# Kernel tuning notes

Hardware: AMD Instinct MI355X
Metric: run time of the kernel (lower is better)

The kernel has to match this reference:

```python
import math
import numpy as np
import jax
import jax.numpy as jnp
from jax import lax

D_MODEL = 1024
BATCH = 2
SEQ = 16384
DEPTH = 2

GRID_W = 64
CTX_LEN = 256
N_MIXERS = 4
GROUP_WIDTH = D_MODEL // N_MIXERS
MIX_WIDTH = N_MIXERS * GROUP_WIDTH
HEAD_DIM = 64
D_FF = 4 * D_MODEL
EPS = 1e-6
NEG_INF = -1e30
ROPE_BASE = 10000.0

DA_HEADS = GROUP_WIDTH // HEAD_DIM
DA_QK_DIM = HEAD_DIM // 2
DA_V_DIM = HEAD_DIM
DA_Q_BLOCK = 128
HG_HEADS = 4
HG_DK = GROUP_WIDTH // HG_HEADS
HG_DV = GROUP_WIDTH // HG_HEADS
HG_CHUNK = 64
NA_HEADS = GROUP_WIDTH // HEAD_DIM
NA_KH = 8
NA_KW = 16
NA_Q_BLOCK_W = 16
NA_BAND_W = 2 * NA_KW
SW_HEADS = GROUP_WIDTH // HEAD_DIM
SW_KV_HEADS = 2
SW_GROUPS = SW_HEADS // SW_KV_HEADS
SW_WINDOW = 128
SW_BLOCK = 128

IN_SIZES = (GROUP_WIDTH, GROUP_WIDTH, GROUP_WIDTH,
            GROUP_WIDTH, GROUP_WIDTH, GROUP_WIDTH, GROUP_WIDTH, GROUP_WIDTH,
            GROUP_WIDTH, GROUP_WIDTH, GROUP_WIDTH,
            SW_HEADS * HEAD_DIM, SW_KV_HEADS * HEAD_DIM, SW_KV_HEADS * HEAD_DIM)
IN_COLS = sum(IN_SIZES)


def rmsnorm(x, g):
    xf = x.astype(jnp.float32)
    y = xf * lax.rsqrt(jnp.mean(xf * xf, axis=-1, keepdims=True) + EPS)
    return (y * g.astype(jnp.float32)).astype(x.dtype)


def split_heads(x, n_heads, head_dim):
    b, s, _ = x.shape
    return x.reshape(b, s, n_heads, head_dim).transpose(0, 2, 1, 3)


def merge_heads(x):
    b, n, s, d = x.shape
    return x.transpose(0, 2, 1, 3).reshape(b, s, n * d)


def split_cols(p):
    idx = np.cumsum(IN_SIZES)[:-1].tolist()
    return jnp.split(p, idx, axis=-1)


def axial_rope_tables(n_tokens, rot_dim, dtype):
    t = jnp.arange(n_tokens, dtype=jnp.int32)
    row = (t // GRID_W).astype(jnp.float32)
    col = (t % GRID_W).astype(jnp.float32)
    axis_dim = rot_dim // 2
    inv_freq = ROPE_BASE ** (-jnp.arange(0, axis_dim, 2, dtype=jnp.float32) / axis_dim)
    ang_r = row[:, None] * inv_freq
    ang_c = col[:, None] * inv_freq
    return tuple(a.astype(dtype) for a in (jnp.cos(ang_r), jnp.sin(ang_r), jnp.cos(ang_c), jnp.sin(ang_c)))


def rotate(x, cos, sin):
    x1, x2 = jnp.split(x, 2, axis=-1)
    return jnp.concatenate([x1 * cos - x2 * sin, x1 * sin + x2 * cos], axis=-1)


def apply_axial_rope(x, tables):
    cos_r, sin_r, cos_c, sin_c = tables
    x_row, x_col = jnp.split(x, 2, axis=-1)
    return jnp.concatenate([rotate(x_row, cos_r, sin_r), rotate(x_col, cos_c, sin_c)], axis=-1)


def adaln_params(cond, w_mod, b_mod):
    return jnp.split(jax.nn.silu(cond) @ w_mod + b_mod, 6, axis=-1)


def modulate(x, g, shift, scale):
    return rmsnorm(x, g) * (1.0 + scale) + shift


def squared_relu_mlp(h, w1, w2):
    return jnp.square(jax.nn.relu(h @ w1)) @ w2


def diff_attention(lat, ctx, q_gain, k_gain, lam_vecs, sub_gain, lam_init, rope_tabs, need_ctx):
    q_l, k_l, v_l = lat
    q_c, k_c, v_c = ctx

    def qk(x, gain, rope):
        b, s, _ = x.shape
        x = rmsnorm(split_heads(x, 2 * DA_HEADS, DA_QK_DIM), gain)
        if rope:
            x = apply_axial_rope(x, rope_tabs)
        return x.reshape(b, DA_HEADS, 2, s, DA_QK_DIM)

    ql, kl = qk(q_l, q_gain, True), qk(k_l, k_gain, True)
    kc = qk(k_c, k_gain, False)
    vl, vc = split_heads(v_l, DA_HEADS, DA_V_DIM), split_heads(v_c, DA_HEADS, DA_V_DIM)
    k_all = jnp.concatenate([kc, kl], axis=3)
    v_all = jnp.concatenate([vc, vl], axis=2)
    lv = lam_vecs.astype(jnp.float32)
    lam = jnp.exp(jnp.sum(lv[0] * lv[1])) - jnp.exp(jnp.sum(lv[2] * lv[3])) + lam_init
    scale = DA_QK_DIM ** -0.5

    def attend(q, k, v):
        s = jnp.einsum('bhmqd,bhmkd->bhmqk', q, k).astype(jnp.float32) * scale
        a = jax.nn.softmax(s, axis=-1)
        a = a[:, :, 0] - lam * a[:, :, 1]
        return jnp.einsum('bhqk,bhkd->bhqd', a.astype(v.dtype), v)

    def finish(o):
        return merge_heads(rmsnorm(o, sub_gain) * (1.0 - lam_init))

    b, _, _, s, _ = ql.shape
    nb = s // DA_Q_BLOCK
    qb = ql.reshape(b, DA_HEADS, 2, nb, DA_Q_BLOCK, DA_QK_DIM).transpose(3, 0, 1, 2, 4, 5)
    o = lax.map(lambda q_blk: attend(q_blk, k_all, v_all), qb)
    o = o.transpose(1, 2, 0, 3, 4).reshape(b, DA_HEADS, s, DA_V_DIM)
    out_c = finish(attend(qk(q_c, q_gain, False), kc, vc)) if need_ctx else None
    return finish(o), out_c


def hgrn2_chunk_scan(q, k, v, log_f, state0, need_out):
    b, h, t, _ = q.shape
    dv = v.shape[-1]
    n = t // HG_CHUNK

    def chunks(a):
        return a.astype(jnp.float32).reshape(b, h, n, HG_CHUNK, a.shape[-1]).transpose(2, 0, 1, 3, 4)

    lower = jnp.tril(jnp.ones((HG_CHUNK, HG_CHUNK), dtype=bool))[:, :, None]

    def step(state, inp):
        qc, kc, vc, gc = inp
        cum = jnp.cumsum(gc, axis=2)
        last = cum[:, :, -1]
        new_state = jnp.exp(last)[..., None] * state + jnp.einsum(
            'bhsk,bhsv->bhkv', kc * jnp.exp(last[:, :, None] - cum), vc)
        if not need_out:
            return new_state, None
        o_inter = jnp.einsum('bhtk,bhkv->bhtv', qc * jnp.exp(cum), state)
        rel = jnp.where(lower, cum[:, :, :, None, :] - cum[:, :, None, :, :], -jnp.inf)
        scores = jnp.einsum('bhtk,bhsk,bhtsk->bhts', qc, kc, jnp.exp(rel))
        o_intra = jnp.einsum('bhts,bhsv->bhtv', scores, vc)
        return new_state, o_inter + o_intra

    state, out = lax.scan(step, state0.astype(jnp.float32),
                          (chunks(q), chunks(k), chunks(v), chunks(log_f)))
    if need_out:
        out = out.transpose(1, 2, 0, 3, 4).reshape(b, h, t, dv).astype(v.dtype)
    return out, state


def hgrn2_mixer(lat, ctx, lower_bound, out_gain, need_ctx):
    def prep(parts):
        q, i, g, f_fw, f_bw = parts
        dirs = []
        for f, lb in ((f_fw, lower_bound[0]), (f_bw, lower_bound[1])):
            f = lb + (1.0 - lb) * jax.nn.sigmoid(f.astype(jnp.float32))
            dirs.append((split_heads(jnp.log(f), HG_HEADS, HG_DK), split_heads(1.0 - f, HG_HEADS, HG_DK)))
        return split_heads(q, HG_HEADS, HG_DK), split_heads(i, HG_HEADS, HG_DV), g, dirs

    ql, vl, gl, dirs_l = prep(lat)
    qc, vc, gc, dirs_c = prep(ctx)
    b = ql.shape[0]
    zero_state = jnp.zeros((b, HG_HEADS, HG_DK, HG_DV), jnp.float32)
    out_l, out_c = 0.0, 0.0
    for d, flip in enumerate((False, True)):
        rev = (lambda a: jnp.flip(a, axis=2)) if flip else (lambda a: a)
        logf_c, k_c = dirs_c[d]
        logf_l, k_l = dirs_l[d]
        o_c, s_c = hgrn2_chunk_scan(rev(qc), rev(k_c), rev(vc), rev(logf_c), zero_state, need_ctx)
        o_l, _ = hgrn2_chunk_scan(rev(ql), rev(k_l), rev(vl), rev(logf_l), s_c, True)
        out_l = out_l + rev(o_l)
        if need_ctx:
            out_c = out_c + rev(o_c)

    def finish(o, g):
        return merge_heads(rmsnorm(o, out_gain)) * jax.nn.silu(g)

    return finish(out_l, gl), (finish(out_c, gc) if need_ctx else None)


def neighbourhood_attention(lat, ctx, q_gain, k_gain, rpb, need_ctx):
    q_l, k_l, v_l = lat
    q_c, k_c, v_c = ctx
    ql = rmsnorm(split_heads(q_l, NA_HEADS, HEAD_DIM), q_gain)
    kl = rmsnorm(split_heads(k_l, NA_HEADS, HEAD_DIM), k_gain)
    vl = split_heads(v_l, NA_HEADS, HEAD_DIM)
    kc = rmsnorm(split_heads(k_c, NA_HEADS, HEAD_DIM), k_gain)
    vc = split_heads(v_c, NA_HEADS, HEAD_DIM)
    b, h, s, d = ql.shape
    rows = s // GRID_W
    kh = min(NA_KH, rows)
    ncb = GRID_W // NA_Q_BLOCK_W
    scale = d ** -0.5
    q_cols = (jnp.arange(ncb) * NA_Q_BLOCK_W)[:, None] + jnp.arange(NA_Q_BLOCK_W)
    win_start = jnp.clip(q_cols - NA_KW // 2, 0, GRID_W - NA_KW)
    band_start = jnp.clip(jnp.arange(ncb) * NA_Q_BLOCK_W - NA_KW // 2, 0, GRID_W - NA_BAND_W)
    key_cols = band_start[:, None] + jnp.arange(NA_BAND_W)
    kcol = key_cols[:, None, :]
    col_valid = (kcol >= win_start[..., None]) & (kcol < win_start[..., None] + NA_KW)
    dj = jnp.clip(kcol - q_cols[..., None], -(NA_KW - 1), NA_KW - 1) + (NA_KW - 1)
    rpb_cols = rpb.astype(jnp.float32)[:, :, dj]
    row_start = jnp.clip(jnp.arange(rows) - NA_KH // 2, 0, rows - kh)
    kl_g = kl.reshape(b, h, rows, GRID_W, d)
    vl_g = vl.reshape(b, h, rows, GRID_W, d)
    q_rows = ql.reshape(b, h, rows, ncb, NA_Q_BLOCK_W, d).transpose(2, 0, 1, 3, 4, 5)
    n_lat = kh * NA_BAND_W

    def one_row(args):
        r, rs, q = args
        k_band = lax.dynamic_slice_in_dim(kl_g, rs, kh, axis=2)[:, :, :, key_cols]
        v_band = lax.dynamic_slice_in_dim(vl_g, rs, kh, axis=2)[:, :, :, key_cols]
        s_lat = jnp.einsum('bhcqd,bhrckd->bhcqrk', q, k_band).astype(jnp.float32) * scale
        di = rs + jnp.arange(kh) - r + (NA_KH - 1)
        bias = rpb_cols[:, di].transpose(0, 2, 3, 1, 4)
        s_lat = jnp.where(col_valid[:, :, None, :], s_lat + bias, NEG_INF)
        s_ctx = jnp.einsum('bhcqd,bhkd->bhcqk', q, kc).astype(jnp.float32) * scale
        a = jax.nn.softmax(jnp.concatenate(
            [s_lat.reshape(b, h, ncb, NA_Q_BLOCK_W, n_lat), s_ctx], axis=-1), axis=-1).astype(q.dtype)
        a_lat = a[..., :n_lat].reshape(b, h, ncb, NA_Q_BLOCK_W, kh, NA_BAND_W)
        return (jnp.einsum('bhcqrk,bhrckd->bhcqd', a_lat, v_band)
                + jnp.einsum('bhcqk,bhkd->bhcqd', a[..., n_lat:], vc))

    o = lax.map(one_row, (jnp.arange(rows), row_start, q_rows))
    o = o.transpose(1, 2, 0, 3, 4, 5).reshape(b, h, s, d)
    out_c = None
    if need_ctx:
        qc = rmsnorm(split_heads(q_c, NA_HEADS, HEAD_DIM), q_gain)
        sc = jnp.einsum('bhqd,bhkd->bhqk', qc, kc).astype(jnp.float32) * scale
        out_c = merge_heads(jnp.einsum('bhqk,bhkd->bhqd', jax.nn.softmax(sc, axis=-1).astype(vc.dtype), vc))
    return merge_heads(o), out_c


def softmax_with_sink(scores, sink_b):
    sink_col = jnp.broadcast_to(sink_b, scores.shape[:-1] + (1,))
# ... rest of the reference not shown
```

## Files before the change

### kernel.hip

```cpp
#include <hip/hip_runtime.h>
#include <hip/hip_cooperative_groups.h>
#include <cstdio>
#include <cstdint>
namespace cg = cooperative_groups;

#ifndef MULTI_LAUNCH
#define MULTI_LAUNCH 0
#endif

#define DI __device__ __forceinline__
typedef unsigned short bf16_t;
typedef short bf16x8 __attribute__((ext_vector_type(8)));
typedef float f32x16 __attribute__((ext_vector_type(16)));
typedef float f32x4 __attribute__((ext_vector_type(4)));
typedef float f32x2 __attribute__((ext_vector_type(2)));
typedef unsigned u32x4 __attribute__((ext_vector_type(4)));
typedef unsigned u32x2 __attribute__((ext_vector_type(2)));
typedef __bf16 bf16x2_t __attribute__((ext_vector_type(2)));

constexpr int SEQ = 16384, CTX = 256, DM = 1024, TL = 32768, TC = 512, TA = 33280, NP = 3328, DFF = 4096, UA = 16640;
constexpr int NCHUNK = 260;
constexpr float EPS = 1e-6f, LOG2E = 1.4426950408889634f;
constexpr int SMEM_BYTES = 73728;
constexpr int LDS_STRIDE = 144;
// ... 69 lines not shown
        sc[i] = v / (1.f + expf(-v));
      }
      __syncthreads();
      const int kg = tid >> 6, j = tid & 63;
      float a0 = 0.f, a1 = 0.f, a2 = 0.f;
      const float* wp = p.w_mod + ((size_t)l * 1024 + kg * 256) * 6144 + col0 + j;
#pragma unroll 8
      for (int k = 0; k < 256; ++k) {
        const float w = wp[(size_t)k * 6144];
        a0 += sc[kg * 256 + k] * w; a1 += sc[1024 + kg * 256 + k] * w; a2 += sc[2048 + kg * 256 + k] * w;
      }
      red[(kg * 3 + 0) * 64 + j] = a0; red[(kg * 3 + 1) * 64 + j] = a1; red[(kg * 3 + 2) * 64 + j] = a2;
      __syncthreads();
      if (tid < 192) {
        const int cond = tid >> 6, jj = tid & 63;
        float s = p.b_mod[l * 6144 + col0 + jj];
#pragma unroll
        for (int g = 0; g < 4; ++g) s += red[(g * 3 + cond) * 64 + jj];
        p.mod[(l * 3 + cond) * 6144 + col0 + jj] = s;
      }
    } else {
      int idx = it - n_mod;
      const int l = idx / per_layer; idx -= l * per_layer;
      const float* src; bf16_t* dst; int K, N;
      if (idx < t_in) { src = p.w_in + (size_t)l * 1024 * NP; dst = p.WinT + (size_t)l * NP * 1024; K = 1024; N = NP; }
      else if (idx < t_in + t_out) { idx -= t_in; src = p.w_out + (size_t)l * 1024 * 1024; dst = p.WoutT + (size_t)l * 1024 * 1024; K = 1024; N = 1024; }
      else if (idx < t_in + t_out + t_f1) { idx -= t_in + t_out; src = p.w_ff1 + (size_t)l * 1024 * DFF; dst = p.W1T + (size_t)l * DFF * 1024; K = 1024; N = DFF; }
      else { idx -= t_in + t_out + t_f1; src = p.w_ff2 + (size_t)l * DFF * 1024; dst = p.W2T + (size_t)l * 1024 * DFF; K = DFF; N = 1024; }
      const int ntn = N >> 6, kt = idx / ntn, nt = idx % ntn, k0 = kt * 64, n0 = nt * 64;
#pragma unroll
      for (int i = 0; i < 4; ++i) {
        const int r = (tid >> 4) + 16 * i, c4 = (tid & 15) * 4;
        const f32x4 v = *(const f32x4*)(src + (size_t)(k0 + r) * N + n0 + c4);
        fs[r * 65 + c4] = v[0]; fs[r * 65 + c4 + 1] = v[1]; fs[r * 65 + c4 + 2] = v[2]; fs[r * 65 + c4 + 3] = v[3];
      }
      __syncthreads();
      const int n = tid >> 2, kq = (tid & 3) * 16;
      u32x4 w0, w1;
#pragma unroll
      for (int i = 0; i < 4; ++i) {
        w0[i] = pk2(fs[(kq + 2 * i) * 65 + n], fs[(kq + 2 * i + 1) * 65 + n]);
        w1[i] = pk2(fs[(kq + 8 + 2 * i) * 65 + n], fs[(kq + 8 + 2 * i + 1) * 65 + n]);
      }
      bf16_t* dp = dst + (size_t)(n0 + n) * K + k0 + kq;
      *(u32x4*)dp = w0; *(u32x4*)(dp + 8) = w1;
    }
    __syncthreads();
  }
}

DI void norm_phase(const float* lat, const float* ctxp, int nrows, const float* g, const float* modl, int shift_off, int scale_off,
                   bf16_t* H, int bid, int nb) {
  const int wave = ltid() >> 6, lane = ltid() & 63;
  for (int r4 = bid; r4 < nrows / 4; r4 += nb) {
    const int row = r4 * 4 + wave;
    const float* src = row < TL ? lat + (size_t)row * DM : ctxp + (size_t)(row - TL) * DM;
    const int mi = row < TL ? (row >> 14) : 2;
    const float* sh = modl + mi * 6144 + shift_off;
    const float* sc = modl + mi * 6144 + scale_off;
    f32x4 v[4]; float ss = 0.f;
#pragma unroll
    for (int i = 0; i < 4; ++i) { v[i] = *(const f32x4*)(src + lane * 4 + 256 * i); ss += v[i][0] * v[i][0] + v[i][1] * v[i][1] + v[i][2] * v[i][2] + v[i][3] * v[i][3]; }
    ss = wave_sum(ss);
    const float rs = rsqrtf(ss * (1.f / 1024.f) + EPS);
#pragma unroll
    for (int i = 0; i < 4; ++i) {
      const int col = lane * 4 + 256 * i;
      const f32x4 gg = *(const f32x4*)(g + col), s4 = *(const f32x4*)(sc + col), h4 = *(const f32x4*)(sh + col);
      float y[4];
#pragma unroll
      for (int j = 0; j < 4; ++j) y[j] = (v[i][j] * rs * gg[j]) * (1.f + s4[j]) + h4[j];
      u32x2 w; w[0] = pk2(y[0], y[1]); w[1] = pk2(y[2], y[3]);
      *(u32x2*)(H + (size_t)row * DM + col) = w;
    }
  }
}

struct EpiBf16 {
  static constexpr bool kBf16 = true;
  DI static float act(float v) { return v; }
  bf16_t* O; int ldc;
  DI void operator()(int m, int n, f32x4 v) const {
    u32x2 w; w[0] = pk2(v[0], v[1]); w[1] = pk2(v[2], v[3]);
    *(u32x2*)(O + (size_t)m * ldc + n) = w;
  }
};
struct EpiRelu2 {
  static constexpr bool kBf16 = true;
  DI static float act(float v) { const float t = fmaxf(v, 0.f); return t * t; }
  bf16_t* O; int ldc;
  DI void operator()(int m, int n, f32x4 v) const {
    float y[4];
#pragma unroll
    for (int j = 0; j < 4; ++j) { const float t = fmaxf(v[j], 0.f); y[j] = t * t; }
    u32x2 w; w[0] = pk2(y[0], y[1]); w[1] = pk2(y[2], y[3]);
    *(u32x2*)(O + (size_t)m * ldc + n) = w;
  }
};
struct EpiResid {
  static constexpr bool kBf16 = false;
  const float* sl; const float* sc; float* dl; float* dc; const float* gate; int row0;
  DI void operator()(int m, int n, f32x4 v) const {
    const int row = m + row0;
    const float* s = row < TL ? sl + (size_t)row * DM : sc + (size_t)(row - TL) * DM;
    float* d = row < TL ? dl + (size_t)row * DM : dc + (size_t)(row - TL) * DM;
    const int mi = row < TL ? (row >> 14) : 2;
    const f32x4 g = *(const f32x4*)(gate + mi * 6144 + n);
    const f32x4 r = *(const f32x4*)(s + n);
    f32x4 o;
#pragma unroll
    for (int j = 0; j < 4; ++j) o[j] = r[j] + g[j] * v[j];
    *(f32x4*)(d + n) = o;
  }
};

template <class Epi>
DI void gemm_phase(const bf16_t* A, const bf16_t* Bt, int mtiles, int ntiles, int K, const Epi& epi, unsigned char* smem, int bid, int nb) {
  const int tid = ltid(), lane = tid & 63, wave = tid >> 6;
  const int wm = wave & 1, wn = wave >> 1, l31 = lane & 31, hh = lane >> 5;
  unsigned char* As0 = smem;
  unsigned char* Bs0 = smem + 2 * 128 * LDS_STRIDE;
  const int nk = K >> 6;
  const int ldrow = tid >> 3, ldcol = (tid & 7) * 8;
  const int total = mtiles * ntiles;
  const int xper = (nb >> 3) > 0 ? (nb >> 3) : 1;
  const int xcd = nb >= 8 ? (bid & 7) : 0, xj = nb >= 8 ? (bid >> 3) : bid, xstep = nb >= 8 ? 8 : 1;
// ... 262 lines not shown
      const float y1 = v[32 + i], y2 = v[48 + i];
      v[32 + i] = y1 * cc - y2 * sc; v[48 + i] = y1 * sc + y2 * cc;
    }
  }
  const float qs = isq ? (0.125f * LOG2E) : 1.f;
#pragma unroll
  for (int i = 0; i < 8; ++i) {
    u32x4 w;
#pragma unroll
    for (int q = 0; q < 4; ++q) w[q] = pk2(v[8 * i + 2 * q] * qs, v[8 * i + 2 * q + 1] * qs);
    *(u32x4*)(ptr + 8 * i) = w;
  }
}

DI void vt_item(const Params& p, int it, unsigned char* smem) {
  const int tid = ltid();
  const int hv = it % 10, ug = (it / 10) % NCHUNK, b = it / (10 * NCHUNK);
  int vcol; bf16_t* dst;
  if (hv < 4) { vcol = 512 + 64 * hv; dst = p.VtA + (size_t)(b * 4 + hv) * 64 * UA; }
  else if (hv < 8) { vcol = 2560 + 64 * (hv - 4); dst = p.VtC + (size_t)(b * 4 + hv - 4) * 64 * UA; }
  else { vcol = 3200 + 64 * (hv - 8); dst = p.VtD + (size_t)(b * 2 + hv - 8) * 64 * UA; }
  const int u0 = ug * 64;
  bf16_t* tile = (bf16_t*)smem;
  {
    const int tk = tid >> 2, seg = (tid & 3) * 16;
    const int row = rowOfU(b, u0 + tk);
    const bf16_t* src = p.P + (size_t)row * NP + vcol + seg;
    const u32x4 w0 = *(const u32x4*)src, w1 = *(const u32x4*)(src + 8);
    unsigned* tp = (unsigned*)(tile + tk * 66 + seg);
#pragma unroll
    for (int q = 0; q < 4; ++q) { tp[q] = w0[q]; tp[4 + q] = w1[q]; }
  }
  __syncthreads();
  {
    const int dv = tid >> 2, tq = (tid & 3) * 16;
    u32x4 w0, w1;
#pragma unroll
    for (int q = 0; q < 4; ++q) {
      w0[q] = (unsigned)tile[(tq + 2 * q) * 66 + dv] | ((unsigned)tile[(tq + 2 * q + 1) * 66 + dv] << 16);
      w1[q] = (unsigned)tile[(tq + 8 + 2 * q) * 66 + dv] | ((unsigned)tile[(tq + 8 + 2 * q + 1) * 66 + dv] << 16);
    }
    bf16_t* dp = dst + (size_t)dv * UA + u0 + tq;
    *(u32x4*)dp = w0; *(u32x4*)(dp + 8) = w1;
  }
  __syncthreads();
}

DI int hg_row(int b, int d, int n, int pp) {
  if (n < 4) { const int c = d ? 255 - (64 * n + pp) : 64 * n + pp; return TL + b * CTX + c; }
  const int t = d ? SEQ - 1 - (64 * (n - 4) + pp) : 64 * (n - 4) + pp;
  return b * SEQ + t;
}

DI void prefix64(float* cumT, float* psum, int tid, float (&c)[16]) {
  const int k = tid & 63, qd = tid >> 6;
  float* row = cumT + k * 68 + 16 * qd;
#pragma unroll
  for (int i4 = 0; i4 < 4; ++i4) { const f32x4 t = *(const f32x4*)(row + 4 * i4); c[4 * i4] = t[0]; c[4 * i4 + 1] = t[1]; c[4 * i4 + 2] = t[2]; c[4 * i4 + 3] = t[3]; }
#pragma unroll
  for (int i = 1; i < 16; ++i) c[i] += c[i - 1];
  psum[qd * 64 + k] = c[15];
  __syncthreads();
  float off = 0.f;
#pragma unroll
  for (int q = 0; q < 3; ++q) off += (q < qd) ? psum[q * 64 + k] : 0.f;
#pragma unroll
  for (int i = 0; i < 16; ++i) c[i] += off;
#pragma unroll
  for (int i4 = 0; i4 < 4; ++i4) { f32x4 t = {c[4 * i4], c[4 * i4 + 1], c[4 * i4 + 2], c[4 * i4 + 3]}; *(f32x4*)(row + 4 * i4) = t; }
}

DI void hgsum_item(const Params& p, int layer, int it, unsigned char* smem) {
  const int tid = ltid();
  const int n = it % NCHUNK, chain = it / NCHUNK, d = chain & 1, hh = (chain >> 1) & 3, b = chain >> 3;
  float* cumT = (float*)smem;
  float* wk = cumT + 64 * 68;
  float* vv = wk + 64 * 64;
  float* psum = vv + 64 * 64;
  const int pp = tid >> 2, kq = (tid & 3) * 16;
  {
    const int row = hg_row(b, d, n, pp);
    const bf16_t* pr = p.P + (size_t)row * NP;
    const bf16_t* fp = pr + 1536 + d * 256 + hh * 64 + kq;
    const bf16_t* vp = pr + 1024 + hh * 64 + kq;
    const u32x4 f0 = *(const u32x4*)fp, f1 = *(const u32x4*)(fp + 8), v0 = *(const u32x4*)vp, v1 = *(const u32x4*)(vp + 8);
    float fx[16], vx[16];
#pragma unroll
    for (int q = 0; q < 4; ++q) { fx[2 * q] = bf_lo(f0[q]); fx[2 * q + 1] = bf_hi(f0[q]); fx[8 + 2 * q] = bf_lo(f1[q]); fx[8 + 2 * q + 1] = bf_hi(f1[q]);
                                  vx[2 * q] = bf_lo(v0[q]); vx[2 * q + 1] = bf_hi(v0[q]); vx[8 + 2 * q] = bf_lo(v1[q]); vx[8 + 2 * q + 1] = bf_hi(v1[q]); }
#pragma unroll
    for (int j = 0; j < 16; ++j) {
      const float lb = hg_lb(p, layer, d, hh * 64 + kq + j);
      const float sg = 1.f / (1.f + expf(-fx[j]));
      const float f = lb + (1.f - lb) * sg;
      cumT[(kq + j) * 68 + pp] = logf(f) * LOG2E;
      wk[pp * 64 + kq + j] = 1.f - f;
      vv[pp * 64 + kq + j] = vx[j];
    }
  }
  __syncthreads();
  { float c[16]; prefix64(cumT, psum, tid, c); }
  __syncthreads();
#pragma unroll
  for (int j = 0; j < 16; ++j) {
    const int k = kq + j;
    wk[pp * 64 + k] *= fexp2(cumT[k * 68 + 63] - cumT[k * 68 + pp]);
  }
  __syncthreads();
  {
    const int kg = tid >> 6, v = tid & 63;
    float acc[16];
#pragma unroll
    for (int j = 0; j < 16; ++j) acc[j] = 0.f;
    for (int q = 0; q < 64; ++q) {
      const float vq = vv[q * 64 + v];
#pragma unroll
      for (int j4 = 0; j4 < 4; ++j4) {
        const f32x4 w4 = *(const f32x4*)(wk + q * 64 + kg * 16 + 4 * j4);
#pragma unroll
        for (int a = 0; a < 4; ++a) acc[4 * j4 + a] += w4[a] * vq;
      }
    }
    float* L = p.HL + ((size_t)(chain * NCHUNK + n)) * 4096;
#pragma unroll
    for (int j = 0; j < 16; ++j) L[(kg * 16 + j) * 64 + v] = acc[j];
    if (tid < 64) p.Hdec[(chain * NCHUNK + n) * 64 + tid] = fexp2(cumT[tid * 68 + 63]);
  }
  __syncthreads();
}

DI void prep_phase(const Params& p, int layer, unsigned char* smem, int bid, int nb) {
  constexpr int n_hg = 16 * NCHUNK;
  constexpr int n_vt = 2 * NCHUNK * 10;
  constexpr int n_p32 = TA * 16 / 256;
  constexpr int n_p64 = TA * 14 / 256;
  constexpr int total = n_hg + n_vt + n_p32 + n_p64;
  for (int it = bid; it < total; it += nb) {
    if (it < n_hg) hgsum_item(p, layer, it, smem);
    else if (it < n_hg + n_vt) vt_item(p, it - n_hg, smem);
    else if (it < n_hg + n_vt + n_p32) prep32_item(p, layer, it - n_hg - n_vt);
    else prep64_item(p, layer, it - n_hg - n_vt - n_p32);
  }
}

DI void scan_item(const Params& p, int it) {
  const int chain = it >> 4, e = (it & 15) * 256 + ltid(), k = e >> 6;
  float* L = p.HL + (size_t)chain * NCHUNK * 4096 + e;
  const float* dc = p.Hdec + chain * NCHUNK * 64 + k;
  float S = 0.f;
  for (int n0 = 0; n0 < NCHUNK; n0 += 10) {
    float l[10], dd[10];
#pragma unroll
    for (int j = 0; j < 10; ++j) { l[j] = L[(size_t)(n0 + j) * 4096]; dd[j] = dc[(n0 + j) * 64]; }
#pragma unroll
    for (int j = 0; j < 10; ++j) { L[(size_t)(n0 + j) * 4096] = S; S = dd[j] * S + l[j]; }
  }
}

DI void attnA_block(const Params& p, int layer, unsigned char* smem, int b, int h, int qrow_blk, int ubeg, int uend) {
  const int tid = ltid512(), wave = tid >> 6;
  const int lane = tid & 63, qi = lane & 31, hh = lane >> 5;
  const int qrow0 = qrow_blk + wave * 32;
  const int pr = (qi & 19) | ((qi & 4) << 1) | ((qi & 8) >> 1);
  const float lam_init = layer == 0 ? 0.2f : 0.35550906759096f;
  float gq = lane < 32 ? fabsf(p.da_q_gain[layer * 32 + lane]) : 0.f, gk = lane < 32 ? fabsf(p.da_k_gain[layer * 32 + lane]) : 0.f;
  gq = wave_max(gq); gk = wave_max(gk);
  const float negM2 = -(0.17677669529663687f * LOG2E * 32.f * 1.02f) * gq * gk;
  float la = 0.f, lb_ = 0.f;
  if (lane < 32) { const float* lv = p.da_lambda + layer * 128; la = lv[lane] * lv[32 + lane]; lb_ = lv[64 + lane] * lv[96 + lane]; }
  la = wave_sum(la); lb_ = wave_sum(lb_);
  const float lam = expf(la) - expf(lb_) + lam_init;

  const bf16_t* qp = p.P + (size_t)(qrow0 + qi) * NP + h * 64 + 8 * hh;
  bf16x8 qf[2][2];
#pragma unroll
  for (int m = 0; m < 2; ++m)
#pragma unroll
    for (int ks = 0; ks < 2; ++ks) qf[m][ks] = *(const bf16x8*)(qp + m * 32 + ks * 16);
  f32x16 o[2][2];
#pragma unroll
  for (int m = 0; m < 2; ++m)
#pragma unroll
    for (int dh = 0; dh < 2; ++dh)
#pragma unroll
      for (int i = 0; i < 16; ++i) o[m][dh][i] = 0.f;
  float ls[2] = {0.f, 0.f};
  constexpr int VSTR = 272, KBYTES = 128 * LDS_STRIDE, STG = KBYTES + 64 * VSTR;
  const int krow = tid >> 3, kch = tid & 7;
  const int vrow = tid >> 4, vch = tid & 15;
  const bf16_t* kg = p.P + 256 + h * 64 + kch * 8;
  const bf16_t* vg = p.VtA + ((size_t)((b * 4 + h) * 64 + vrow)) * UA + vch * 8;
  u32x4 rk0, rk1, rv0, rv1;
  rk0 = *(const u32x4*)(kg + (size_t)rowOfU(b, ubeg + krow) * NP);
  rk1 = *(const u32x4*)(kg + (size_t)rowOfU(b, ubeg + krow + 64) * NP);
  rv0 = *(const u32x4*)(vg + ubeg);
  rv1 = *(const u32x4*)(vg + (size_t)32 * UA + ubeg);
  __syncthreads();
  asm volatile("" :: "v"(qf[0][0]), "v"(qf[0][1]), "v"(qf[1][0]), "v"(qf[1][1]));
  {
    unsigned char* Ks = smem; unsigned char* Vs = smem + KBYTES;
    *(u32x4*)(Ks + krow * LDS_STRIDE + kch * 16) = rk0; *(u32x4*)(Ks + (krow + 64) * LDS_STRIDE + kch * 16) = rk1;
    *(u32x4*)(Vs + vrow * VSTR + vch * 16) = rv0; *(u32x4*)(Vs + (vrow + 32) * VSTR + vch * 16) = rv1;
  }
  __syncthreads();
  int buf = 0;
  for (int u0 = ubeg; u0 < uend; u0 += 128) {
    const int un = u0 + 128 < uend ? u0 + 128 : ubeg;
    rk0 = *(const u32x4*)(kg + (size_t)rowOfU(b, un + krow) * NP);
// ... 178 lines not shown
  if (!isC) l += fexp2(p.sw_sink[layer * 4 + hq] * LOG2E + negM2);
  const float il = 1.f / l;
  bf16_t* op = p.MO + (size_t)(qrow0 + qi) * DM + (isC ? 512 : 768) + hq * 64;
#pragma unroll
  for (int dh = 0; dh < 2; ++dh)
#pragma unroll
    for (int g = 0; g < 4; ++g) {
      const int dv = 32 * dh + 8 * g + 4 * hh;
      u32x2 w;
      w[0] = pk2(o[dh][4 * g] * il, o[dh][4 * g + 1] * il);
      w[1] = pk2(o[dh][4 * g + 2] * il, o[dh][4 * g + 3] * il);
      *(u32x2*)(op + dv) = w;
    }
}

DI void mix_phase(const Params& p, int layer, unsigned char* smem, unsigned char* smem_all, int bid, int nb, int rrank) {
  const int wave = ltid() >> 6;
  const int n_scan = 256, n_lat = 1024, n_ctx = layer == 0 ? 16 : 0;
  const int e0 = n_scan, e1 = e0 + n_lat, e2 = e1 + n_ctx, e3 = e2 + n_lat, e4 = e3 + n_lat, e5 = e4 + n_ctx, e6 = e5 + n_ctx;
  {
    const int rnb_ = nb >> 1, per_r = (rnb_ >> 3) > 0 ? (rnb_ >> 3) : 1;
    const int bh = rrank / per_r, jj = rrank - bh * per_r;
    if (bh < 8)
      for (int qb = jj; qb < 64; qb += per_r) attnA_block(p, layer, smem_all, bh >> 2, bh & 3, (bh >> 2) * SEQ + qb * 256, 0, UA);
    if (layer == 0)
      for (int j = rrank; j < 8; j += rnb_) attnA_block(p, layer, smem_all, j >> 2, j & 3, TL + (j >> 2) * CTX, 0, CTX);
    __syncthreads();
  }
  float* rpb_lds = (float*)smem;
  for (int i = ltid(); i < 4 * 465; i += 256) rpb_lds[i] = p.na_rpb[layer * 4 * 465 + i] * LOG2E;
  __syncthreads();
  for (int it = 2 * rrank + (bid & 1); it < e6; it += nb) {
    if (it < e0) scan_item(p, it);
    else if (it < e1) {
    } else if (it < e2) {
    } else if (it < e3) {
      const int j = it - e2, qb = j & 127, hq = (j >> 7) & 3, b = j >> 9;
      const int t0 = qb * 128 + wave * 32;
      attn64_wave<1>(p, layer, b, hq, b * SEQ + t0, t0, rpb_lds, smem + 8192 + wave * W64_BYTES);
    } else if (it < e4) {
      const int j = it - e3, qb = j & 127, hq = (j >> 7) & 3, b = j >> 9;
      const int t0 = qb * 128 + wave * 32;
      attn64_wave<0>(p, layer, b, hq, b * SEQ + t0, t0, rpb_lds, smem + 8192 + wave * W64_BYTES);
    } else if (it < e5) {
      const int j = it - e4, qb = j & 1, hq = (j >> 1) & 3, b = j >> 3;
      attn64_wave<3>(p, layer, b, hq, TL + b * CTX + qb * 128 + wave * 32, 0, rpb_lds, smem + 8192 + wave * W64_BYTES);
    } else {
      const int j = it - e5, qb = j & 1, hq = (j >> 1) & 3, b = j >> 3;
      attn64_wave<2>(p, layer, b, hq, TL + b * CTX + qb * 128 + wave * 32, 0, rpb_lds, smem + 8192 + wave * W64_BYTES);
    }
  }
}

template <int D>
DI void hgrn_dir(const Params& p, int layer, unsigned char* smem, int b, int hh, int n, float (&o)[16]) {
  const int tid = ltid();
  const int chain = (b * 4 + hh) * 2 + D;
  float* cumT = (float*)smem;
  float* qT = cumT + 64 * 68;
  float* kT = qT + 64 * 68;
  float* vv = kT + 64 * 68;
  float* psum = vv + 64 * 64;
  float kreg[16], qreg[16];
  {
    const int pp = tid >> 2, kq = (tid & 3) * 16;
    const int row = hg_row(b, D, n, pp);
    const bf16_t* pr = p.P + (size_t)row * NP;
    const bf16_t* qp = pr + 768 + hh * 64 + kq;
    const bf16_t* fp = pr + 1536 + D * 256 + hh * 64 + kq;
    const bf16_t* vp = pr + 1024 + hh * 64 + kq;
    const u32x4 q0 = *(const u32x4*)qp, q1 = *(const u32x4*)(qp + 8), f0 = *(const u32x4*)fp, f1 = *(const u32x4*)(fp + 8),
                v0 = *(const u32x4*)vp, v1 = *(const u32x4*)(vp + 8);
    float qx[16], fx[16], vx[16];
#pragma unroll
    for (int q = 0; q < 4; ++q) {
      qx[2 * q] = bf_lo(q0[q]); qx[2 * q + 1] = bf_hi(q0[q]); qx[8 + 2 * q] = bf_lo(q1[q]); qx[8 + 2 * q + 1] = bf_hi(q1[q]);
      fx[2 * q] = bf_lo(f0[q]); fx[2 * q + 1] = bf_hi(f0[q]); fx[8 + 2 * q] = bf_lo(f1[q]); fx[8 + 2 * q + 1] = bf_hi(f1[q]);
      vx[2 * q] = bf_lo(v0[q]); vx[2 * q + 1] = bf_hi(v0[q]); vx[8 + 2 * q] = bf_lo(v1[q]); vx[8 + 2 * q + 1] = bf_hi(v1[q]);
    }
#pragma unroll
    for (int j = 0; j < 16; ++j) {
      const float lb = hg_lb(p, layer, D, hh * 64 + kq + j);
      const float sg = 1.f / (1.f + expf(-fx[j]));
      const float f = lb + (1.f - lb) * sg;
      cumT[(kq + j) * 68 + pp] = logf(f) * LOG2E;
      qT[(kq + j) * 68 + pp] = qx[j];
      qreg[j] = qx[j];
      kreg[j] = 1.f - f;
      vv[pp * 64 + kq + j] = vx[j];
    }
    const float* Sg = p.HL + ((size_t)(chain * NCHUNK + n)) * 4096 + tid * 16;
#pragma unroll
    for (int i = 0; i < 4; ++i) *(f32x4*)(kT + tid * 16 + 4 * i) = *(const f32x4*)(Sg + 4 * i);
  }
  __syncthreads();
  {
    float c[16];
    prefix64(cumT, psum, tid, c);
    float* qrow = qT + (tid & 63) * 68 + 16 * (tid >> 6);
#pragma unroll
    for (int i4 = 0; i4 < 4; ++i4) {
      f32x4 t = *(const f32x4*)(qrow + 4 * i4);
#pragma unroll
      for (int a = 0; a < 4; ++a) t[a] *= fexp2(c[4 * i4 + a]);
      *(f32x4*)(qrow + 4 * i4) = t;
    }
  }
  __syncthreads();
  const int tg = tid >> 6, v = tid & 63, tgp = D ? 3 - tg : tg;
  {
#pragma unroll 2
    for (int k = 0; k < 64; ++k) {
      const float Sv = kT[k * 64 + v];
#pragma unroll
      for (int j4 = 0; j4 < 4; ++j4) {
        const f32x4 q4 = *(const f32x4*)(qT + k * 68 + 16 * tgp + 4 * j4);
#pragma unroll
        for (int a = 0; a < 4; ++a) { const int j = 4 * j4 + a; o[D ? 15 - j : j] += q4[a] * Sv; }
      }
    }
  }
  __syncthreads();
  {
    const int pp = tid >> 2, kq = (tid & 3) * 16;
#pragma unroll
    for (int j = 0; j < 16; ++j) { kT[(kq + j) * 68 + pp] = kreg[j]; qT[(kq + j) * 68 + pp] = qreg[j]; }
  }
  __syncthreads();
  const int bt = tid >> 4, bs = tid & 15;
  float sc[4][4];
#pragma unroll
  for (int a = 0; a < 4; ++a)
#pragma unroll
    for (int c = 0; c < 4; ++c) sc[a][c] = 0.f;
  if (bs <= bt) {
    for (int k = 0; k < 64; ++k) {
      const f32x4 ct = *(const f32x4*)(cumT + k * 68 + 4 * bt), qt = *(const f32x4*)(qT + k * 68 + 4 * bt);
      const f32x4 cs = *(const f32x4*)(cumT + k * 68 + 4 * bs), ks = *(const f32x4*)(kT + k * 68 + 4 * bs);
      const float ref = ct[0];
      float et[4], es[4];
#pragma unroll
      for (int a = 0; a < 4; ++a) { et[a] = qt[a] * fexp2(ct[a] - ref); es[a] = ks[a] * fexp2(ref - cs[a]); }
#pragma unroll
      for (int a = 0; a < 4; ++a)
#pragma unroll
        for (int c = 0; c < 4; ++c) sc[a][c] += et[a] * es[c];
    }
  }
  __syncthreads();
#pragma unroll
  for (int a = 0; a < 4; ++a) {
    f32x4 w;
#pragma unroll
    for (int c = 0; c < 4; ++c) w[c] = (bs <= bt && (4 * bs + c) <= (4 * bt + a)) ? sc[a][c] : 0.f;
    *(f32x4*)(kT + (4 * bt + a) * 68 + 4 * bs) = w;
  }
  __syncthreads();
  {
    const int send = 4 * (tgp + 1);
    for (int s4 = 0; s4 < send; ++s4) {
      float vq[4];
#pragma unroll
      for (int c = 0; c < 4; ++c) vq[c] = vv[(4 * s4 + c) * 64 + v];
#pragma unroll
      for (int j = 0; j < 16; ++j) {
        const f32x4 w = *(const f32x4*)(kT + (16 * tgp + j) * 68 + 4 * s4);
        o[D ? 15 - j : j] += w[0] * vq[0] + w[1] * vq[1] + w[2] * vq[2] + w[3] * vq[3];
      }
    }
  }
  __syncthreads();
}

DI void hgout_phase(const Params& p, int layer, unsigned char* smem, int bid, int nb) {
  const int tid = ltid();
  const int n_lat = 2 * 4 * 256, n_ctx = layer == 0 ? 2 * 4 * 4 : 0;
  for (int it = bid; it < n_lat + n_ctx; it += nb) {
    int b, hh, n0, n1, rowbase;
    if (it < n_lat) { const int m = it & 255; hh = (it >> 8) & 3; b = it >> 10; n0 = 4 + m; n1 = 4 + 255 - m; rowbase = b * SEQ + 64 * m; }
    else { const int j = it - n_lat, mc = j & 3; hh = (j >> 2) & 3; b = j >> 4; n0 = mc; n1 = 3 - mc; rowbase = TL + b * CTX + 64 * mc; }
    float o[16];
#pragma unroll
    for (int j = 0; j < 16; ++j) o[j] = 0.f;
    hgrn_dir<0>(p, layer, smem, b, hh, n0, o);
    hgrn_dir<1>(p, layer, smem, b, hh, n1, o);
    const int tg = tid >> 6, v = tid & 63;
    const float og = p.hg_out_gain[layer * 64 + v];
#pragma unroll
    for (int j = 0; j < 16; ++j) {
      const int row = rowbase + 16 * tg + j;
      const float ss = wave_sum(o[j] * o[j]);
      const float r = rsqrtf(ss * (1.f / 64.f) + EPS);
      const unsigned short gb = p.P[(size_t)row * NP + 1280 + hh * 64 + v];
      const float gx = __uint_as_float(((unsigned)gb) << 16);
      const float y = o[j] * r * og * (gx / (1.f + expf(-gx)));
      p.MO[(size_t)row * DM + 256 + hh * 64 + v] = tobf(y);
    }
  }
}

#if MULTI_LAUNCH
#define SYNC_OR_RETURN(ph) do { if (phase_sel == (ph)) return; } while (0)
#define RUN(ph) (phase_sel == (ph))
#else
#define RUN(ph) (true)
#endif

__global__ void __launch_bounds__(512) fwd_kernel(Params p, int phase_sel) {
  __shared__ __attribute__((aligned(16))) unsigned char smem_all[2 * SMEM_BYTES];
  const int rbid = blockIdx.x, rnb = gridDim.x;
  const int vb = __builtin_amdgcn_readfirstlane((int)(threadIdx.x >> 8));
  const int bid = rbid * 2 + vb, nb = rnb * 2;
  unsigned char* smem = smem_all + vb * SMEM_BYTES;
#if !MULTI_LAUNCH
  cg::grid_group grid = cg::this_grid();
#define GSYNC() grid.sync()
#else
#define GSYNC() do {} while (0)
#endif
  __shared__ int s_rank[2];
  if (threadIdx.x == 0) { const unsigned x = xcc_id(); s_rank[0] = (int)x; s_rank[1] = (int)atomicAdd(&p.xcnt[x], 1u); }
  int ph = 0;
  if (RUN(ph)) phase0(p, smem, bid, nb);
  GSYNC(); ++ph;
  if (threadIdx.x == 0) {
    int r = s_rank[1];
    for (int y = 0; y < s_rank[0]; ++y) r += (int)__hip_atomic_load(&p.xcnt[y], __ATOMIC_RELAXED, __HIP_MEMORY_SCOPE_AGENT);
    s_rank[0] = r;
  }
  __syncthreads();
  const int rrank = __builtin_amdgcn_readfirstlane(s_rank[0]);
  for (int layer = 0; layer < 2; ++layer) {
    const float* modl = p.mod + layer * 3 * 6144;
    const float* rl = layer == 0 ? p.x : p.out;
    const float* rc = layer == 0 ? p.ctx : p.Xc;
    if (RUN(ph)) norm_phase(rl, rc, TA, p.norm1_g + layer * DM, modl, 0, 1024, p.H, bid, nb);
    GSYNC(); ++ph;
    if (RUN(ph)) { EpiBf16 e{p.P, NP}; gemm_phase512(p.H, p.WinT + (size_t)layer * NP * 1024, TA / 256, NP / 256, 1024, 1024, 1, e, smem_all, rrank, rnb); }
    GSYNC(); ++ph;
    if (RUN(ph)) prep_phase(p, layer, smem, bid, nb);
    GSYNC(); ++ph;
    if (RUN(ph)) mix_phase(p, layer, smem, smem_all, bid, nb, rrank);
    GSYNC(); ++ph;
    if (RUN(ph)) hgout_phase(p, layer, smem, bid, nb);
    GSYNC(); ++ph;
    const int mrows = layer == 0 ? TA : TL;
    if (RUN(ph)) { EpiResid e{rl, rc, p.out, p.Xc, modl + 2048, 0}; gemm_phase512(p.MO, p.WoutT + (size_t)layer * 1024 * 1024, mrows / 256, 4, 1024, 1024, 1, e, smem_all, rrank, rnb); }
    GSYNC(); ++ph;
    if (RUN(ph)) norm_phase(p.out, p.Xc, mrows, p.norm2_g + layer * DM, modl, 3072, 4096, p.H, bid, nb);
// ... 62 lines not shown
```

Measured before the change: 6.398 ms.

## Use bf16 MFMA for HGRN chunk state and output matmuls, transpose LDS layouts

The scalar FMA loops in the HGRN chunk-summary and output phases are replaced with 16x16x32 bf16 MFMA instructions. The v/w/state tiles in LDS are transposed so MFMA operands can be loaded, and the output RMS-norm gating is rewritten around the MFMA accumulator layout. The norm phase now handles two rows per wave to overlap loads, and the state-scan unroll grows from 10 to 26. Operands are rounded from fp32 to bf16 before the matmuls, which lowers the precision of the recurrent state contributions.

```diff
diff --git a/kernel.hip b/kernel.hip
--- a/kernel.hip
+++ b/kernel.hip
@@ -145,26 +145,38 @@
 DI void norm_phase(const float* lat, const float* ctxp, int nrows, const float* g, const float* modl, int shift_off, int scale_off,
                    bf16_t* H, int bid, int nb) {
   const int wave = ltid() >> 6, lane = ltid() & 63;
-  for (int r4 = bid; r4 < nrows / 4; r4 += nb) {
-    const int row = r4 * 4 + wave;
-    const float* src = row < TL ? lat + (size_t)row * DM : ctxp + (size_t)(row - TL) * DM;
-    const int mi = row < TL ? (row >> 14) : 2;
-    const float* sh = modl + mi * 6144 + shift_off;
-    const float* sc = modl + mi * 6144 + scale_off;
-    f32x4 v[4]; float ss = 0.f;
-#pragma unroll
-    for (int i = 0; i < 4; ++i) { v[i] = *(const f32x4*)(src + lane * 4 + 256 * i); ss += v[i][0] * v[i][0] + v[i][1] * v[i][1] + v[i][2] * v[i][2] + v[i][3] * v[i][3]; }
-    ss = wave_sum(ss);
-    const float rs = rsqrtf(ss * (1.f / 1024.f) + EPS);
-#pragma unroll
-    for (int i = 0; i < 4; ++i) {
-      const int col = lane * 4 + 256 * i;
-      const f32x4 gg = *(const f32x4*)(g + col), s4 = *(const f32x4*)(sc + col), h4 = *(const f32x4*)(sh + col);
-      float y[4];
-#pragma unroll
-      for (int j = 0; j < 4; ++j) y[j] = (v[i][j] * rs * gg[j]) * (1.f + s4[j]) + h4[j];
-      u32x2 w; w[0] = pk2(y[0], y[1]); w[1] = pk2(y[2], y[3]);
-      *(u32x2*)(H + (size_t)row * DM + col) = w;
+  for (int r8 = bid; r8 < nrows / 8; r8 += nb) {
+    f32x4 v[2][4]; float ss[2] = {0.f, 0.f};
+#pragma unroll
+    for (int h = 0; h < 2; ++h) {
+      const int row = r8 * 8 + wave + 4 * h;
+      const float* src = row < TL ? lat + (size_t)row * DM : ctxp + (size_t)(row - TL) * DM;
+#pragma unroll
+      for (int i = 0; i < 4; ++i) v[h][i] = *(const f32x4*)(src + lane * 4 + 256 * i);
+    }
+#pragma unroll
+    for (int h = 0; h < 2; ++h) {
+#pragma unroll
+      for (int i = 0; i < 4; ++i) ss[h] += v[h][i][0] * v[h][i][0] + v[h][i][1] * v[h][i][1] + v[h][i][2] * v[h][i][2] + v[h][i][3] * v[h][i][3];
+      ss[h] = wave_sum(ss[h]);
+    }
+#pragma unroll
+    for (int h = 0; h < 2; ++h) {
+      const int row = r8 * 8 + wave + 4 * h;
+      const int mi = row < TL ? (row >> 14) : 2;
+      const float* sh = modl + mi * 6144 + shift_off;
+      const float* sc = modl + mi * 6144 + scale_off;
+      const float rs = rsqrtf(ss[h] * (1.f / 1024.f) + EPS);
+#pragma unroll
+      for (int i = 0; i < 4; ++i) {
+        const int col = lane * 4 + 256 * i;
+        const f32x4 gg = *(const f32x4*)(g + col), s4 = *(const f32x4*)(sc + col), h4 = *(const f32x4*)(sh + col);
+        float y[4];
+#pragma unroll
+        for (int j = 0; j < 4; ++j) y[j] = (v[h][i][j] * rs * gg[j]) * (1.f + s4[j]) + h4[j];
+        u32x2 w; w[0] = pk2(y[0], y[1]); w[1] = pk2(y[2], y[3]);
+        *(u32x2*)(H + (size_t)row * DM + col) = w;
+      }
     }
   }
 }
@@ -533,6 +545,12 @@
   return b * SEQ + t;
 }
 
+#define MFMA16(a, b, c) __builtin_amdgcn_mfma_f32_16x16x32_bf16((a), (b), (c), 0, 0, 0)
+DI bf16x8 pack8(const f32x4& a, const f32x4& b) {
+  u32x4 w; w[0] = pk2(a[0], a[1]); w[1] = pk2(a[2], a[3]); w[2] = pk2(b[0], b[1]); w[3] = pk2(b[2], b[3]);
+  return __builtin_bit_cast(bf16x8, w);
+}
+
 DI void prefix64(float* cumT, float* psum, int tid, float (&c)[16]) {
   const int k = tid & 63, qd = tid >> 6;
   float* row = cumT + k * 68 + 16 * qd;
@@ -555,9 +573,9 @@
   const int tid = ltid();
   const int n = it % NCHUNK, chain = it / NCHUNK, d = chain & 1, hh = (chain >> 1) & 3, b = chain >> 3;
   float* cumT = (float*)smem;
-  float* wk = cumT + 64 * 68;
-  float* vv = wk + 64 * 64;
-  float* psum = vv + 64 * 64;
+  float* wT = cumT + 64 * 68;
+  float* vT = wT + 64 * 68;
+  float* psum = vT + 64 * 68;
   const int pp = tid >> 2, kq = (tid & 3) * 16;
   {
     const int row = hg_row(b, d, n, pp);
@@ -575,8 +593,8 @@
       const float sg = 1.f / (1.f + expf(-fx[j]));
       const float f = lb + (1.f - lb) * sg;
       cumT[(kq + j) * 68 + pp] = logf(f) * LOG2E;
-      wk[pp * 64 + kq + j] = 1.f - f;
-      vv[pp * 64 + kq + j] = vx[j];
+      wT[(kq + j) * 68 + pp] = 1.f - f;
+      vT[(kq + j) * 68 + pp] = vx[j];
     }
   }
   __syncthreads();
@@ -585,26 +603,30 @@
 #pragma unroll
   for (int j = 0; j < 16; ++j) {
     const int k = kq + j;
-    wk[pp * 64 + k] *= fexp2(cumT[k * 68 + 63] - cumT[k * 68 + pp]);
+    wT[k * 68 + pp] *= fexp2(cumT[k * 68 + 63] - cumT[k * 68 + pp]);
   }
   __syncthreads();
   {
-    const int kg = tid >> 6, v = tid & 63;
-    float acc[16];
-#pragma unroll
-    for (int j = 0; j < 16; ++j) acc[j] = 0.f;
-    for (int q = 0; q < 64; ++q) {
-      const float vq = vv[q * 64 + v];
-#pragma unroll
-      for (int j4 = 0; j4 < 4; ++j4) {
-        const f32x4 w4 = *(const f32x4*)(wk + q * 64 + kg * 16 + 4 * j4);
-#pragma unroll
-        for (int a = 0; a < 4; ++a) acc[4 * j4 + a] += w4[a] * vq;
+    const int wv = tid >> 6, lane = tid & 63, lc = lane & 15, lq = lane >> 4;
+    f32x4 acc[4];
+#pragma unroll
+    for (int vt = 0; vt < 4; ++vt) acc[vt] = (f32x4){0.f, 0.f, 0.f, 0.f};
+#pragma unroll
+    for (int ks = 0; ks < 2; ++ks) {
+      const float* ar = wT + (16 * wv + lc) * 68 + 32 * ks + 8 * lq;
+      const bf16x8 af = pack8(*(const f32x4*)ar, *(const f32x4*)(ar + 4));
+#pragma unroll
+      for (int vt = 0; vt < 4; ++vt) {
+        const float* br = vT + (16 * vt + lc) * 68 + 32 * ks + 8 * lq;
+        const bf16x8 bf = pack8(*(const f32x4*)br, *(const f32x4*)(br + 4));
+        acc[vt] = MFMA16(af, bf, acc[vt]);
       }
     }
     float* L = p.HL + ((size_t)(chain * NCHUNK + n)) * 4096;
 #pragma unroll
-    for (int j = 0; j < 16; ++j) L[(kg * 16 + j) * 64 + v] = acc[j];
+    for (int vt = 0; vt < 4; ++vt)
+#pragma unroll
+      for (int i = 0; i < 4; ++i) L[(16 * wv + 4 * lq + i) * 64 + 16 * vt + lc] = acc[vt][i];
     if (tid < 64) p.Hdec[(chain * NCHUNK + n) * 64 + tid] = fexp2(cumT[tid * 68 + 63]);
   }
   __syncthreads();
@@ -629,12 +651,12 @@
   float* L = p.HL + (size_t)chain * NCHUNK * 4096 + e;
   const float* dc = p.Hdec + chain * NCHUNK * 64 + k;
   float S = 0.f;
-  for (int n0 = 0; n0 < NCHUNK; n0 += 10) {
-    float l[10], dd[10];
-#pragma unroll
-    for (int j = 0; j < 10; ++j) { l[j] = L[(size_t)(n0 + j) * 4096]; dd[j] = dc[(n0 + j) * 64]; }
-#pragma unroll
-    for (int j = 0; j < 10; ++j) { L[(size_t)(n0 + j) * 4096] = S; S = dd[j] * S + l[j]; }
+  for (int n0 = 0; n0 < NCHUNK; n0 += 26) {
+    float l[26], dd[26];
+#pragma unroll
+    for (int j = 0; j < 26; ++j) { l[j] = L[(size_t)(n0 + j) * 4096]; dd[j] = dc[(n0 + j) * 64]; }
+#pragma unroll
+    for (int j = 0; j < 26; ++j) { L[(size_t)(n0 + j) * 4096] = S; S = dd[j] * S + l[j]; }
   }
 }
 
@@ -919,15 +941,16 @@
   }
 }
 
+
 template <int D>
-DI void hgrn_dir(const Params& p, int layer, unsigned char* smem, int b, int hh, int n, float (&o)[16]) {
+DI void hgrn_dir(const Params& p, int layer, unsigned char* smem, int b, int hh, int n, f32x4 (&acc)[4]) {
   const int tid = ltid();
   const int chain = (b * 4 + hh) * 2 + D;
   float* cumT = (float*)smem;
   float* qT = cumT + 64 * 68;
   float* kT = qT + 64 * 68;
-  float* vv = kT + 64 * 68;
-  float* psum = vv + 64 * 64;
+  float* vT = kT + 64 * 68;
+  float* psum = vT + 64 * 68;
   float kreg[16], qreg[16];
   {
     const int pp = tid >> 2, kq = (tid & 3) * 16;
@@ -938,6 +961,10 @@
     const bf16_t* vp = pr + 1024 + hh * 64 + kq;
     const u32x4 q0 = *(const u32x4*)qp, q1 = *(const u32x4*)(qp + 8), f0 = *(const u32x4*)fp, f1 = *(const u32x4*)(fp + 8),
                 v0 = *(const u32x4*)vp, v1 = *(const u32x4*)(vp + 8);
+    const float* Sg = p.HL + ((size_t)(chain * NCHUNK + n)) * 4096 + tid * 16;
+    f32x4 s4[4];
+#pragma unroll
+    for (int i = 0; i < 4; ++i) s4[i] = *(const f32x4*)(Sg + 4 * i);
     float qx[16], fx[16], vx[16];
 #pragma unroll
     for (int q = 0; q < 4; ++q) {
@@ -954,11 +981,9 @@
       qT[(kq + j) * 68 + pp] = qx[j];
       qreg[j] = qx[j];
       kreg[j] = 1.f - f;
-      vv[pp * 64 + kq + j] = vx[j];
-    }
-    const float* Sg = p.HL + ((size_t)(chain * NCHUNK + n)) * 4096 + tid * 16;
-#pragma unroll
-    for (int i = 0; i < 4; ++i) *(f32x4*)(kT + tid * 16 + 4 * i) = *(const f32x4*)(Sg + 4 * i);
+      vT[(kq + j) * 68 + pp] = vx[j];
+      kT[(kq + j) * 68 + pp] = s4[j >> 2][j & 3];
+    }
   }
   __syncthreads();
   {
@@ -974,16 +999,20 @@
     }
   }
   __syncthreads();
-  const int tg = tid >> 6, v = tid & 63, tgp = D ? 3 - tg : tg;
+  const int wv = tid >> 6, lane = tid & 63, lc = lane & 15, lq = lane >> 4;
+  const int ppos = D ? 16 * (3 - wv) + 15 - lc : 16 * wv + lc;
   {
-#pragma unroll 2
-    for (int k = 0; k < 64; ++k) {
-      const float Sv = kT[k * 64 + v];
-#pragma unroll
-      for (int j4 = 0; j4 < 4; ++j4) {
-        const f32x4 q4 = *(const f32x4*)(qT + k * 68 + 16 * tgp + 4 * j4);
-#pragma unroll
-        for (int a = 0; a < 4; ++a) { const int j = 4 * j4 + a; o[D ? 15 - j : j] += q4[a] * Sv; }
+#pragma unroll
+    for (int ks = 0; ks < 2; ++ks) {
+      f32x4 b0, b1;
+#pragma unroll
+      for (int j = 0; j < 4; ++j) { b0[j] = qT[(32 * ks + 8 * lq + j) * 68 + ppos]; b1[j] = qT[(32 * ks + 8 * lq + 4 + j) * 68 + ppos]; }
+      const bf16x8 bf = pack8(b0, b1);
+#pragma unroll
+      for (int vt = 0; vt < 4; ++vt) {
+        const float* ar = kT + (16 * vt + lc) * 68 + 32 * ks + 8 * lq;
+        const bf16x8 af = pack8(*(const f32x4*)ar, *(const f32x4*)(ar + 4));
+        acc[vt] = MFMA16(af, bf, acc[vt]);
       }
     }
   }
@@ -1024,15 +1053,15 @@
   }
   __syncthreads();
   {
-    const int send = 4 * (tgp + 1);
-    for (int s4 = 0; s4 < send; ++s4) {
-      float vq[4];
-#pragma unroll
-      for (int c = 0; c < 4; ++c) vq[c] = vv[(4 * s4 + c) * 64 + v];
-#pragma unroll
-      for (int j = 0; j < 16; ++j) {
-        const f32x4 w = *(const f32x4*)(kT + (16 * tgp + j) * 68 + 4 * s4);
-        o[D ? 15 - j : j] += w[0] * vq[0] + w[1] * vq[1] + w[2] * vq[2] + w[3] * vq[3];
+#pragma unroll
+    for (int ks = 0; ks < 2; ++ks) {
+      const float* br = kT + ppos * 68 + 32 * ks + 8 * lq;
+      const bf16x8 bf = pack8(*(const f32x4*)br, *(const f32x4*)(br + 4));
+#pragma unroll
+      for (int vt = 0; vt < 4; ++vt) {
+        const float* ar = vT + (16 * vt + lc) * 68 + 32 * ks + 8 * lq;
+        const bf16x8 af = pack8(*(const f32x4*)ar, *(const f32x4*)(ar + 4));
+        acc[vt] = MFMA16(af, bf, acc[vt]);
       }
     }
   }
@@ -1046,22 +1075,31 @@
     int b, hh, n0, n1, rowbase;
     if (it < n_lat) { const int m = it & 255; hh = (it >> 8) & 3; b = it >> 10; n0 = 4 + m; n1 = 4 + 255 - m; rowbase = b * SEQ + 64 * m; }
     else { const int j = it - n_lat, mc = j & 3; hh = (j >> 2) & 3; b = j >> 4; n0 = mc; n1 = 3 - mc; rowbase = TL + b * CTX + 64 * mc; }
-    float o[16];
-#pragma unroll
-    for (int j = 0; j < 16; ++j) o[j] = 0.f;
-    hgrn_dir<0>(p, layer, smem, b, hh, n0, o);
-    hgrn_dir<1>(p, layer, smem, b, hh, n1, o);
-    const int tg = tid >> 6, v = tid & 63;
-    const float og = p.hg_out_gain[layer * 64 + v];
-#pragma unroll
-    for (int j = 0; j < 16; ++j) {
-      const int row = rowbase + 16 * tg + j;
-      const float ss = wave_sum(o[j] * o[j]);
-      const float r = rsqrtf(ss * (1.f / 64.f) + EPS);
-      const unsigned short gb = p.P[(size_t)row * NP + 1280 + hh * 64 + v];
-      const float gx = __uint_as_float(((unsigned)gb) << 16);
-      const float y = o[j] * r * og * (gx / (1.f + expf(-gx)));
-      p.MO[(size_t)row * DM + 256 + hh * 64 + v] = tobf(y);
+    f32x4 acc[4];
+#pragma unroll
+    for (int vt = 0; vt < 4; ++vt) acc[vt] = (f32x4){0.f, 0.f, 0.f, 0.f};
+    hgrn_dir<0>(p, layer, smem, b, hh, n0, acc);
+    hgrn_dir<1>(p, layer, smem, b, hh, n1, acc);
+    const int wv = tid >> 6, lane = tid & 63, lc = lane & 15, lq = lane >> 4;
+    const int row = rowbase + 16 * wv + lc;
+    float ss = 0.f;
+#pragma unroll
+    for (int vt = 0; vt < 4; ++vt)
+#pragma unroll
+      for (int i = 0; i < 4; ++i) ss += acc[vt][i] * acc[vt][i];
+    ss += __shfl_xor(ss, 16); ss += __shfl_xor(ss, 32);
+    const float r = rsqrtf(ss * (1.f / 64.f) + EPS);
+#pragma unroll
+    for (int vt = 0; vt < 4; ++vt) {
+      const int v0 = 16 * vt + 4 * lq;
+      const f32x4 og = *(const f32x4*)(p.hg_out_gain + layer * 64 + v0);
+      const u32x2 gw = *(const u32x2*)(p.P + (size_t)row * NP + 1280 + hh * 64 + v0);
+      const float gx[4] = {bf_lo(gw[0]), bf_hi(gw[0]), bf_lo(gw[1]), bf_hi(gw[1])};
+      float y[4];
+#pragma unroll
+      for (int i = 0; i < 4; ++i) y[i] = acc[vt][i] * r * og[i] * (gx[i] / (1.f + expf(-gx[i])));
+      u32x2 w; w[0] = pk2(y[0], y[1]); w[1] = pk2(y[2], y[3]);
+      *(u32x2*)(p.MO + (size_t)row * DM + 256 + hh * 64 + v0) = w;
     }
   }
 }
```

After: 5.924 ms. 7.4% less time.
